# Performance work log

Measured on AMD Instinct MI355X. Metric: run time of the kernel, lower is better.

The kernel has to match this reference:

```python
"""One inference step of a 2-layer hybrid decoder trunk: layer 0 = gated DeltaNet (short causal conv on q/k/v, per-head decay, delta rule, chunked), layer 1 = RetNet multi-scale retention (chunkwise recurrent). Each layer: x + W_out( mixer(RMSNorm(x) W_in) * silu(gate) ). Final RMSNorm.

Inputs:
  x_prompt (BATCH, SEQ, D_MODEL), x_sample (DEC_BATCH, DEC_SEQ, D_MODEL)
  state_gdn_ssm  (N_LAYERS_A, DEC_BATCH, A_HEADS, A_DK, A_DV)   delta-rule state after PAST_LEN tokens
  state_gdn_conv (N_LAYERS_A, DEC_BATCH, CONV_W-1, A_CONV_CH)    last 3 pre-conv q|k|v rows
  state_ret      (N_LAYERS_B, DEC_BATCH, B_HEADS, B_DK, B_DV)   retention state after PAST_LEN tokens
  weights (see setup_inputs)
Output tuple:
  (y_prompt (BATCH,SEQ,D), y_sample (DEC_BATCH,DEC_SEQ,D),
   gdn_ssm_prompt (N_LAYERS_A,BATCH,A_HEADS,A_DK,A_DV), gdn_conv_prompt (N_LAYERS_A,BATCH,CONV_W-1,A_CONV_CH),
   ret_prompt (N_LAYERS_B,BATCH,B_HEADS,B_DK,B_DV),
   gdn_ssm_sample (N_LAYERS_A,DEC_BATCH,...), gdn_conv_sample (N_LAYERS_A,DEC_BATCH,...), ret_sample (N_LAYERS_B,DEC_BATCH,...))
"""
import math
import jax, jax.numpy as jnp
from jax import lax

D_MODEL = 1024
BATCH = 8
SEQ = 2048
DEPTH = 2
DEC_BATCH = 128
DEC_SEQ = 8
PAST_LEN = 16384

N_MIXERS = 2
N_LAYERS_A = (DEPTH + N_MIXERS - 1) // N_MIXERS
N_LAYERS_B = DEPTH // N_MIXERS

A_HEADS = 8
A_DK = 128
A_DV = 128
A_QK = A_HEADS * A_DK
A_VW = A_HEADS * A_DV
A_CONV_CH = 2 * A_QK + A_VW
CONV_W = 4
A_PROJ = A_CONV_CH + A_VW + 2 * A_HEADS

B_HEADS = 4
B_DK = 256
B_DV = 512
B_QK = B_HEADS * B_DK
B_VW = B_HEADS * B_DV
B_PROJ = 2 * B_QK + 2 * B_VW

CHUNK = 64
ROPE_BASE = 10000.0
EPS = 1e-6
F32 = jnp.float32


def _rmsnorm(x, w):
    xf = x.astype(F32)
    return xf * lax.rsqrt(jnp.mean(xf * xf, -1, keepdims=True) + EPS) * w.astype(F32)


def _l2norm(x):
    return x * lax.rsqrt(jnp.sum(x * x, -1, keepdims=True) + EPS)


def _chunk_size(L):
    return L if L <= CHUNK else math.gcd(L, CHUNK)


def _to_chunks(t, C):
    B, L = t.shape[:2]
    t = t.reshape((B, L // C, C) + t.shape[2:])
    return jnp.swapaxes(jnp.moveaxis(t, 1, 0), 2, 3)


def _from_chunks(o):
    n, B, H, C, d = o.shape
    return jnp.transpose(o, (1, 0, 3, 2, 4)).reshape(B, n * C, H, d)


def _short_conv(x, buf, w):
    L = x.shape[1]
    xe = jnp.concatenate([buf.astype(F32), x], axis=1)
    out = sum(xe[:, j:j + L] * w[j] for j in range(CONV_W))
    return jax.nn.silu(out), xe[:, L:]


def _gated_delta_chunked(q, k, v, beta, g, S0):
    '''S_t = a_t (I - b_t k_t k_t^T) S_{t-1} + b_t k_t v_t^T ; o_t = S_t^T q_t (exact, WY form per chunk).
    q,k (B,L,H,DK), v (B,L,H,DV), beta,g (B,L,H) with g = log a_t, S0 (B,H,DK,DV).'''
    L = q.shape[1]
    C = _chunk_size(L)
    dv = v.shape[-1]
    idx = jnp.arange(C)
    strict = idx[:, None] > idx[None, :]
    incl = idx[:, None] >= idx[None, :]
    eye = jnp.eye(C, dtype=F32)

    def step(S, inp):
        qc, kc, vc, bc, gc = inp
        G = jnp.cumsum(gc, axis=-1)
        diff = G[..., :, None] - G[..., None, :]
        dec = jnp.where(incl, jnp.exp(jnp.where(incl, diff, 0.0)), 0.0)
        kk = jnp.einsum('bhid,bhjd->bhij', kc, kc)
        low = jnp.where(strict, bc[..., :, None] * kk * dec, 0.0)
        eG = jnp.exp(G)
        rhs = jnp.concatenate([bc[..., None] * vc, (bc * eG)[..., None] * kc], axis=-1)
        sol = lax.linalg.triangular_solve(low + eye, rhs, left_side=True, lower=True,
                                          unit_diagonal=True)
        u = sol[..., :dv] - jnp.einsum('bhck,bhkv->bhcv', sol[..., dv:], S)
        qk = jnp.einsum('bhid,bhjd->bhij', qc, kc) * dec
        o = eG[..., None] * jnp.einsum('bhck,bhkv->bhcv', qc, S) + jnp.einsum('bhij,bhjv->bhiv', qk, u)
        S_new = (jnp.exp(G[..., -1])[..., None, None] * S
                 + jnp.einsum('bhck,bhcv->bhkv', kc * jnp.exp(G[..., -1:] - G)[..., None], u))
        return S_new, o

    xs = tuple(_to_chunks(t.astype(F32), C) for t in (q, k, v, beta, g))
    S, o = lax.scan(step, S0.astype(F32), xs)
    return _from_chunks(o), S


def _retention_chunked(q, k, v, S0):
    '''S_t = gamma_h S_{t-1} + k_t^T v_t ; o_t = q_t S_t, chunkwise recurrent form.
    q,k (B,L,H,DK), v (B,L,H,DV), S0 (B,H,DK,DV).'''
    L = q.shape[1]
    C = _chunk_size(L)
    lg = jnp.log(1.0 - 2.0 ** (-5.0 - jnp.arange(B_HEADS, dtype=F32)))
    idx = jnp.arange(C, dtype=F32)
    diff = idx[:, None] - idx[None, :]
    D = jnp.where(diff >= 0, jnp.exp(lg[:, None, None] * jnp.maximum(diff, 0.0)), 0.0)
    q_dec = jnp.exp(lg[:, None] * (idx + 1.0))
    k_dec = jnp.exp(lg[:, None] * (C - 1.0 - idx))
    s_dec = jnp.exp(lg * C)

    def step(S, inp):
        qc, kc, vc = inp
        qk = jnp.einsum('bhid,bhjd->bhij', qc, kc) * D
        o = (jnp.einsum('bhij,bhjv->bhiv', qk, vc)
             + q_dec[..., None] * jnp.einsum('bhck,bhkv->bhcv', qc, S))
        S_new = s_dec[:, None, None] * S + jnp.einsum('bhck,bhcv->bhkv', kc * k_dec[..., None], vc)
        return S_new, o

    xs = tuple(_to_chunks(t.astype(F32), C) for t in (q, k, v))
    S, o = lax.scan(step, S0.astype(F32), xs)
    return _from_chunks(o), S


def _rotary(x, pos0):
    L, d = x.shape[1], x.shape[-1]
    half = d // 2
    inv = 1.0 / (ROPE_BASE ** jnp.linspace(0.0, 1.0, half, dtype=F32))
    pos = pos0 + jnp.arange(L, dtype=F32)
    ang = pos[:, None] * inv[None, :]
    cos = jnp.cos(ang)[None, :, None, :]
    sin = jnp.sin(ang)[None, :, None, :]
    x1, x2 = x[..., :half], x[..., half:]
    return jnp.concatenate([x1 * cos - x2 * sin, x1 * sin + x2 * cos], axis=-1)


def _gdn_layer(x, S0, buf, norm_w, w_in, conv_w, a_log, dt_bias, onorm_w, w_out):
    B, L, _ = x.shape
    p = _rmsnorm(x, norm_w) @ w_in.astype(F32)
    mixed, z, b_raw, a_raw = jnp.split(
        p, [A_CONV_CH, A_CONV_CH + A_VW, A_CONV_CH + A_VW + A_HEADS], axis=-1)
    mixed, new_buf = _short_conv(mixed, buf, conv_w.astype(F32))
    q, k, v = jnp.split(mixed, [A_QK, 2 * A_QK], axis=-1)
    q = _l2norm(q.reshape(B, L, A_HEADS, A_DK)) * (A_DK ** -0.5)
    k = _l2norm(k.reshape(B, L, A_HEADS, A_DK))
    v = v.reshape(B, L, A_HEADS, A_DV)
    beta = jax.nn.sigmoid(b_raw)
    g = -jnp.exp(a_log.astype(F32)) * jax.nn.softplus(a_raw + dt_bias.astype(F32))
    o, S = _gated_delta_chunked(q, k, v, beta, g, S0)
    o = _rmsnorm(o, onorm_w) * jax.nn.silu(z.reshape(B, L, A_HEADS, A_DV))
    y = x + (o.reshape(B, L, A_VW) @ w_out.astype(F32)).astype(x.dtype)
    return y, S.astype(x.dtype), new_buf.astype(x.dtype)


def _ret_layer(x, pos0, S0, norm_w, w_in, onorm_w, w_out):
    B, L, _ = x.shape
    p = _rmsnorm(x, norm_w) @ w_in.astype(F32)
    q, k, v, gate = jnp.split(p, [B_QK, 2 * B_QK, 2 * B_QK + B_VW], axis=-1)
    q = _rotary(q.reshape(B, L, B_HEADS, B_DK), pos0)
    k = _rotary(k.reshape(B, L, B_HEADS, B_DK), pos0) * (B_DK ** -0.5)
    v = v.reshape(B, L, B_HEADS, B_DV)
    o, S = _retention_chunked(q, k, v, S0)
    o = _rmsnorm(o, onorm_w) * jax.nn.silu(gate.reshape(B, L, B_HEADS, B_DV))
    y = x + (o.reshape(B, L, B_VW) @ w_out.astype(F32)).astype(x.dtype)
    return y, S.astype(x.dtype)


def _trunk(x, pos0, gdn_S, gdn_conv, ret_S, norm_w, w_in_a, conv_w_a, a_log_a, dt_bias_a,
           onorm_a, w_out_a, w_in_b, onorm_b, w_out_b, final_norm_w):
    sa, ca, sb = [], [], []
    for i in range(DEPTH):
        j = i // N_MIXERS
        if i % N_MIXERS == 0:
            x, s, c = _gdn_layer(x, gdn_S[j], gdn_conv[j], norm_w[i], w_in_a[j], conv_w_a[j],
                                 a_log_a[j], dt_bias_a[j], onorm_a[j], w_out_a[j])
            sa.append(s)
            ca.append(c)
        else:
            x, s = _ret_layer(x, pos0, ret_S[j], norm_w[i], w_in_b[j], onorm_b[j], w_out_b[j])
            sb.append(s)
    y = _rmsnorm(x, final_norm_w).astype(x.dtype)
    return y, jnp.stack(sa), jnp.stack(ca), jnp.stack(sb)


def setup_inputs(seed: int = 0) -> dict:
    key = jax.random.key(seed)
    ks = jax.random.split(key, 16)
    nrm = jax.random.normal
    dt = jnp.exp(jax.random.uniform(ks[8], (N_LAYERS_A, A_HEADS), F32,
                                    math.log(1e-3), math.log(1e-1)))
    return {
        'x_prompt': nrm(ks[0], (BATCH, SEQ, D_MODEL), F32),
        'x_sample': nrm(ks[1], (DEC_BATCH, DEC_SEQ, D_MODEL), F32),
        'state_gdn_ssm': 0.1 * nrm(ks[2], (N_LAYERS_A, DEC_BATCH, A_HEADS, A_DK, A_DV), F32),
        'state_gdn_conv': nrm(ks[3], (N_LAYERS_A, DEC_BATCH, CONV_W - 1, A_CONV_CH), F32),
        'state_ret': 0.1 * nrm(ks[4], (N_LAYERS_B, DEC_BATCH, B_HEADS, B_DK, B_DV), F32),
        'norm_w': 1.0 + 0.02 * nrm(ks[5], (DEPTH, D_MODEL), F32),
        'w_in_a': nrm(ks[6], (N_LAYERS_A, D_MODEL, A_PROJ), F32) * D_MODEL ** -0.5,
        'conv_w_a': nrm(ks[7], (N_LAYERS_A, CONV_W, A_CONV_CH), F32) * CONV_W ** -0.5,
        'a_log_a': jnp.log(jax.random.uniform(ks[9], (N_LAYERS_A, A_HEADS), F32, 1.0, 16.0)),
        'dt_bias_a': dt + jnp.log(-jnp.expm1(-dt)),
        'onorm_a': 1.0 + 0.02 * nrm(ks[10], (N_LAYERS_A, A_DV), F32),
        'w_out_a': nrm(ks[11], (N_LAYERS_A, A_VW, D_MODEL), F32) * A_VW ** -0.5,
        'w_in_b': nrm(ks[12], (N_LAYERS_B, D_MODEL, B_PROJ), F32) * D_MODEL ** -0.5,
        'onorm_b': 1.0 + 0.02 * nrm(ks[13], (N_LAYERS_B, B_HEADS, B_DV), F32),
        'w_out_b': nrm(ks[14], (N_LAYERS_B, B_VW, D_MODEL), F32) * B_VW ** -0.5,
        'final_norm_w': 1.0 + 0.02 * nrm(ks[15], (D_MODEL,), F32),
    }


def reference(x_prompt, x_sample, state_gdn_ssm, state_gdn_conv, state_ret, norm_w, w_in_a,
              conv_w_a, a_log_a, dt_bias_a, onorm_a, w_out_a, w_in_b, onorm_b, w_out_b,
              final_norm_w):
    bp = x_prompt.shape[0]
    dtp = x_prompt.dtype
    z_sa = jnp.zeros((N_LAYERS_A, bp, A_HEADS, A_DK, A_DV), dtp)
    z_ca = jnp.zeros((N_LAYERS_A, bp, CONV_W - 1, A_CONV_CH), dtp)
    z_sb = jnp.zeros((N_LAYERS_B, bp, B_HEADS, B_DK, B_DV), dtp)
    y_prompt, sa_p, ca_p, sb_p = _trunk(x_prompt, 0.0, z_sa, z_ca, z_sb, norm_w, w_in_a,
                                        conv_w_a, a_log_a, dt_bias_a, onorm_a, w_out_a,
                                        w_in_b, onorm_b, w_out_b, final_norm_w)
    y_sample, sa_s, ca_s, sb_s = _trunk(x_sample, float(PAST_LEN), state_gdn_ssm, state_gdn_conv,
                                        state_ret, norm_w, w_in_a, conv_w_a, a_log_a,
                                        dt_bias_a, onorm_a, w_out_a, w_in_b, onorm_b,
                                        w_out_b, final_norm_w)
    return (y_prompt, y_sample, sa_p, ca_p, sb_p, sa_s, ca_s, sb_s)
```

## Files before the change

kernel.hip:

```cpp
#include <hip/hip_runtime.h>
#include <hip/hip_cooperative_groups.h>
#include <cstdio>
namespace cg = cooperative_groups;

#define DI __device__ __forceinline__
#define LAS __attribute__((address_space(3)))
typedef unsigned short bf16_t;
typedef short bf16x8 __attribute__((ext_vector_type(8)));
typedef float f32x2 __attribute__((ext_vector_type(2)));
typedef float f32x4 __attribute__((ext_vector_type(4)));
typedef float f32x16 __attribute__((ext_vector_type(16)));
typedef unsigned u32x2 __attribute__((ext_vector_type(2)));
typedef unsigned u32x4 __attribute__((ext_vector_type(4)));
typedef __bf16 bf2_t __attribute__((ext_vector_type(2)));

constexpr int T_TOK = 17408, T_PR = 16384, DM = 1024;
constexpr int LDP0 = 4352, LDP1 = 6144;
constexpr int NPH = 13;
#ifndef PROBE_MASK
#define PROBE_MASK 0
#endif
constexpr size_t SMEM_BYTES = 153600;

constexpr size_t WS_WTA = 0;
// ... 601 lines not shown
DI void gdn_sample_item(const Params& p, int item, unsigned char* smem) {
    float* raw = (float*)smem;
    float* nwT = raw + 3072;
    float* qeT = nwT + 1024;
    float* kdT = qeT + 1024;
    float* u0 = kdT + 1024;
    float* lowm = u0 + 1024;
    float* qkm = lowm + 64;
    float* Gs = qkm + 64;
    float* part = Gs + 32;
    const bf16_t* P0 = (const bf16_t*)(p.ws + WS_P0);
    int tid_ = threadIdx.x; asm volatile("" : "+v"(tid_));
    const int tid = tid_, lane = tid & 63, wid = tid >> 6;
    const int h = item & 7, b = item >> 3, tok0 = T_PR + b * 8;
#pragma unroll
    for (int m = 0; m < 6; ++m) {
        const int e = tid + 512 * m, row = e / 384, c3 = e - row * 384, sec = c3 >> 7, col = sec * 1024 + h * 128 + (c3 & 127);
        float o = 0.f;
#pragma unroll
        for (int j = 0; j < 4; ++j) { const int tr = row - 3 + j;
            const float x = tr >= 0 ? bf2f(P0[(size_t)(tok0 + tr) * LDP0 + col]) : p.st_conv[(size_t)(b * 3 + (3 + tr)) * 3072 + col];
            o += x * p.conv_w[j * 3072 + col]; }
        raw[sec * 1024 + row * 128 + (c3 & 127)] = silu_f(o);
    }
    if (tid < 8) {
        const float braw = bf2f(P0[(size_t)(tok0 + tid) * LDP0 + 4096 + h]), araw = bf2f(P0[(size_t)(tok0 + tid) * LDP0 + 4104 + h]);
        const float xx = araw + p.dt_bias[h]; const float sp = xx > 20.f ? xx : log1pf(expf(xx));
        Gs[16 + tid] = -expf(p.a_log[h]) * sp;
        Gs[8 + tid] = 1.f / (1.f + expf(-braw));
    }
    lds_barrier();
    { float q0 = raw[wid * 128 + lane], q1 = raw[wid * 128 + 64 + lane], k0 = raw[1024 + wid * 128 + lane], k1 = raw[1024 + wid * 128 + 64 + lane];
      const float sq = wave_sum(q0 * q0 + q1 * q1), sk = wave_sum(k0 * k0 + k1 * k1);
      const float cq = rsqrtf(sq + 1e-6f) * 0.08838834764831845f, ck = rsqrtf(sk + 1e-6f);
      raw[wid * 128 + lane] = q0 * cq; raw[wid * 128 + 64 + lane] = q1 * cq; raw[1024 + wid * 128 + lane] = k0 * ck; raw[1024 + wid * 128 + 64 + lane] = k1 * ck; }
    if (tid == 0) { float a = 0.f; for (int i = 0; i < 8; ++i) { a += Gs[16 + i]; Gs[i] = a; } }
    lds_barrier();
    if (tid < 8) Gs[24 + tid] = expf(Gs[tid]);
    { const int i = wid; const float ki0 = raw[1024 + i * 128 + lane], ki1 = raw[1024 + i * 128 + 64 + lane], qi0 = raw[i * 128 + lane], qi1 = raw[i * 128 + 64 + lane];
      for (int j = 0; j <= i; ++j) { const float kj0 = raw[1024 + j * 128 + lane], kj1 = raw[1024 + j * 128 + 64 + lane];
          const float kk = wave_sum(ki0 * kj0 + ki1 * kj1), qk = wave_sum(qi0 * kj0 + qi1 * kj1);
          const float dec = expf(Gs[i] - Gs[j]);
          if (lane == 0) { lowm[i * 8 + j] = (j < i) ? Gs[8 + i] * kk * dec : 0.f; qkm[i * 8 + j] = qk * dec; } } }
    lds_barrier();
    if (tid < 256) {
        const int isk = tid >> 7, cc = tid & 127; float sol[8];
#pragma unroll
        for (int i = 0; i < 8; ++i) { float r = Gs[8 + i] * (isk ? Gs[24 + i] * raw[1024 + i * 128 + cc] : raw[2048 + i * 128 + cc]);
#pragma unroll
            for (int j = 0; j < i; ++j) r -= lowm[i * 8 + j] * sol[j];
            sol[i] = r; }
#pragma unroll
        for (int i = 0; i < 8; ++i) { if (isk) nwT[cc * 8 + i] = -sol[i]; else u0[i * 128 + cc] = sol[i]; }
    } else {
        const int t2 = tid - 256, which = t2 >> 7, d = t2 & 127;
#pragma unroll
        for (int i = 0; i < 8; ++i) { if (which == 0) qeT[d * 8 + i] = raw[i * 128 + d] * Gs[24 + i]; else kdT[d * 8 + i] = raw[1024 + i * 128 + d] * expf(Gs[7] - Gs[i]); }
    }
    lds_barrier();
    const int dv = tid & 127, qt = tid >> 7;
    const float* S0 = p.st_gdn + (size_t)item * 16384;
    float pu[8], po[8];
#pragma unroll
    for (int c = 0; c < 8; ++c) { pu[c] = 0.f; po[c] = 0.f; }
#pragma unroll 1
    for (int r0 = 0; r0 < 32; r0 += 16) {
        float sv[16];
#pragma unroll
        for (int r = 0; r < 16; ++r) sv[r] = S0[(32 * qt + r0 + r) * 128 + dv];
#pragma unroll
        for (int r = 0; r < 16; ++r) { const int dk = 32 * qt + r0 + r;
            const f32x4 w0 = *(const f32x4*)(nwT + dk * 8), w1 = *(const f32x4*)(nwT + dk * 8 + 4), e0 = *(const f32x4*)(qeT + dk * 8), e1 = *(const f32x4*)(qeT + dk * 8 + 4);
            const float s = sv[r];
            pu[0] += w0.x * s; pu[1] += w0.y * s; pu[2] += w0.z * s; pu[3] += w0.w * s; pu[4] += w1.x * s; pu[5] += w1.y * s; pu[6] += w1.z * s; pu[7] += w1.w * s;
            po[0] += e0.x * s; po[1] += e0.y * s; po[2] += e0.z * s; po[3] += e0.w * s; po[4] += e1.x * s; po[5] += e1.y * s; po[6] += e1.z * s; po[7] += e1.w * s; }
    }
#pragma unroll
    for (int c = 0; c < 8; ++c) { part[(qt * 8 + c) * 128 + dv] = pu[c]; part[4096 + (qt * 8 + c) * 128 + dv] = po[c]; }
    lds_barrier();
    float u[8];
#pragma unroll
    for (int c = 0; c < 8; ++c) u[c] = u0[c * 128 + dv] + part[c * 128 + dv] + part[(8 + c) * 128 + dv] + part[(16 + c) * 128 + dv] + part[(24 + c) * 128 + dv];
    if (qt == 0) {
        bf16_t* oraw = (bf16_t*)(p.ws + WS_ORAW);
#pragma unroll
        for (int c = 0; c < 8; ++c) { float o = part[4096 + c * 128 + dv] + part[4096 + (8 + c) * 128 + dv] + part[4096 + (16 + c) * 128 + dv] + part[4096 + (24 + c) * 128 + dv];
#pragma unroll
            for (int j = 0; j <= c; ++j) o += qkm[c * 8 + j] * u[j];
            oraw[(size_t)(tok0 + c) * 1024 + h * 128 + dv] = f2bf(o); }
    }
    { const float dl = Gs[24 + 7]; float* So = p.out + O_GSS + (size_t)item * 16384;
#pragma unroll 1
      for (int r0 = 0; r0 < 32; r0 += 16) {
          float sv[16];
#pragma unroll
          for (int r = 0; r < 16; ++r) sv[r] = S0[(32 * qt + r0 + r) * 128 + dv];
#pragma unroll
          for (int r = 0; r < 16; ++r) { const int dk = 32 * qt + r0 + r; const f32x4 k0 = *(const f32x4*)(kdT + dk * 8), k1 = *(const f32x4*)(kdT + dk * 8 + 4);
              So[dk * 128 + dv] = dl * sv[r] + k0.x * u[0] + k0.y * u[1] + k0.z * u[2] + k0.w * u[3] + k1.x * u[4] + k1.y * u[5] + k1.z * u[6] + k1.w * u[7]; }
      } }
    lds_barrier();
}
DI void phase_gdn_scan(const Params& p, unsigned char* smem) {
    const int nscan = 64;
    if ((int)blockIdx.x < nscan) {
        _Pragma("unroll") for (int rp = 0; rp <= ((PROBE_MASK >> 13) & 1); ++rp)
        for (int bh = blockIdx.x; bh < 64; bh += nscan) gdn_scan_prompt(p, bh, smem);
    } else {
        _Pragma("unroll") for (int rp = 0; rp <= ((PROBE_MASK >> 14) & 1); ++rp)
        for (int item = blockIdx.x - nscan; item < 1024; item += gridDim.x - nscan) gdn_sample_item(p, item, smem);
    }
}

DI void phase_gdn_gate(const Params& p) {
    const int lane = threadIdx.x & 63, gw = blockIdx.x * 8 + (threadIdx.x >> 6), nw = gridDim.x * 8;
    const bf16_t* oraw = (const bf16_t*)(p.ws + WS_ORAW); const bf16_t* P0 = (const bf16_t*)(p.ws + WS_P0); bf16_t* og = (bf16_t*)(p.ws + WS_OG);
    for (int tok = gw; tok < T_TOK; tok += nw) {
        const u32x4 a0 = *(const u32x4*)(oraw + (size_t)tok * 1024 + 16 * lane), a1 = *(const u32x4*)(oraw + (size_t)tok * 1024 + 16 * lane + 8);
        const u32x4 z0 = *(const u32x4*)(P0 + (size_t)tok * LDP0 + 3072 + 16 * lane), z1 = *(const u32x4*)(P0 + (size_t)tok * LDP0 + 3072 + 16 * lane + 8);
        float o[16], z[16];
        const unsigned au[8] = {a0.x, a0.y, a0.z, a0.w, a1.x, a1.y, a1.z, a1.w}, zu[8] = {z0.x, z0.y, z0.z, z0.w, z1.x, z1.y, z1.z, z1.w};
        float ss = 0.f;
#pragma unroll
        for (int i = 0; i < 8; ++i) { o[2 * i] = bflo(au[i]); o[2 * i + 1] = bfhi(au[i]); z[2 * i] = bflo(zu[i]); z[2 * i + 1] = bfhi(zu[i]); ss += o[2 * i] * o[2 * i] + o[2 * i + 1] * o[2 * i + 1]; }
        ss += __shfl_xor(ss, 1); ss += __shfl_xor(ss, 2); ss += __shfl_xor(ss, 4);
        const float rstd = rsqrtf(ss * (1.f / 128.f) + 1e-6f);
        const int d0 = (16 * lane) & 127;
        unsigned r[8];
#pragma unroll
        for (int i = 0; i < 8; ++i) { const float v0 = o[2 * i] * rstd * p.onorm_a[d0 + 2 * i] * silu_f(z[2 * i]), v1 = o[2 * i + 1] * rstd * p.onorm_a[d0 + 2 * i + 1] * silu_f(z[2 * i + 1]); r[i] = pk_bf16(v0, v1); }
        *(u32x4*)(og + (size_t)tok * 1024 + 16 * lane) = (u32x4){r[0], r[1], r[2], r[3]};
        *(u32x4*)(og + (size_t)tok * 1024 + 16 * lane + 8) = (u32x4){r[4], r[5], r[6], r[7]};
    }
}

DI float ret_lg(int h) { return log1pf(-exp2f(-5.f - (float)h)); }
DI void rot_angle(double pos, double inv, float& sn, float& cs) {
    const double rev = pos * inv * 0.15915494309189535; const float fr = (float)(rev - rint(rev));
    sincosf(fr * 6.283185307179586f, &sn, &cs);
}
DI void phase_ret_prep(const Params& p, unsigned char* smem) {
    bf16_t* qr = (bf16_t*)smem;
    bf16_t* kr = qr + 64 * 264;
    bf16_t* vs = kr + 64 * 264;
    const bf16_t* P1 = (const bf16_t*)(p.ws + WS_P1);
    const f32x2* tabR = (const f32x2*)(p.ws + WS_TABR); const f32x2* tabC = (const f32x2*)(p.ws + WS_TABC);
    const int tid = opaque_tid(), lane = tid & 63, wid = tid >> 6, hh = lane >> 5, l31 = lane & 31;
    for (int item = blockIdx.x; item < 1024; item += gridDim.x) {
        const int n = item & 31, h = (item >> 5) & 3, b = item >> 7;
        const int tok0 = b * 2048 + n * 64;
        const float lg = ret_lg(h);
        unsigned char* blk = p.ws + WS_ROP + (size_t)item * ROP_STRIDE;
        bf16_t* o_qd = (bf16_t*)blk; bf16_t* o_kdT = o_qd + 16384; bf16_t* o_qkD = o_kdT + 16384; bf16_t* o_vT = o_qkD + 4096;
        u32x4 vreg[8];
#pragma unroll
        for (int m = 0; m < 8; ++m) { const int e = tid + 512 * m, row = (e >> 5) & 63, c8 = (e & 31) * 8, half = e >> 11;
            vreg[m] = *(const u32x4*)(P1 + (size_t)(tok0 + row) * LDP1 + 2048 + h * 512 + half * 256 + c8); }
#pragma unroll
        for (int m = 0; m < 2; ++m) {
            const int e = tid + 512 * m, row = e >> 4, i0 = (e & 15) * 8;
            const bf16_t* src = P1 + (size_t)(tok0 + row) * LDP1 + h * 256 + i0;
            const u32x4 q1 = *(const u32x4*)src, q2 = *(const u32x4*)(src + 128), k1 = *(const u32x4*)(src + 1024), k2 = *(const u32x4*)(src + 1152);
            const unsigned q1u[4] = {q1.x, q1.y, q1.z, q1.w}, q2u[4] = {q2.x, q2.y, q2.z, q2.w}, k1u[4] = {k1.x, k1.y, k1.z, k1.w}, k2u[4] = {k2.x, k2.y, k2.z, k2.w};
            float qa[8], qb[8], ka[8], kb[8];
#pragma unroll
            for (int j = 0; j < 8; ++j) {
                const f32x2 tr = tabR[row * 128 + i0 + j], tc = tabC[n * 128 + i0 + j];
                const float cs = tc.x * tr.x - tc.y * tr.y, sn = tc.y * tr.x + tc.x * tr.y;
                const float x1 = (j & 1) ? bfhi(q1u[j >> 1]) : bflo(q1u[j >> 1]), x2 = (j & 1) ? bfhi(q2u[j >> 1]) : bflo(q2u[j >> 1]);
                const float y1 = (j & 1) ? bfhi(k1u[j >> 1]) : bflo(k1u[j >> 1]), y2 = (j & 1) ? bfhi(k2u[j >> 1]) : bflo(k2u[j >> 1]);
                qa[j] = x1 * cs - x2 * sn; qb[j] = x1 * sn + x2 * cs;
                ka[j] = (y1 * cs - y2 * sn) * 0.0625f; kb[j] = (y1 * sn + y2 * cs) * 0.0625f;
            }
            const float qdec = expf(lg * (float)(row + 1));
            u32x4 w;
            w.x = pk_bf16(qa[0], qa[1]); w.y = pk_bf16(qa[2], qa[3]); w.z = pk_bf16(qa[4], qa[5]); w.w = pk_bf16(qa[6], qa[7]); *(u32x4*)(qr + row * 264 + i0) = w;
            w.x = pk_bf16(qb[0], qb[1]); w.y = pk_bf16(qb[2], qb[3]); w.z = pk_bf16(qb[4], qb[5]); w.w = pk_bf16(qb[6], qb[7]); *(u32x4*)(qr + row * 264 + 128 + i0) = w;
            w.x = pk_bf16(ka[0], ka[1]); w.y = pk_bf16(ka[2], ka[3]); w.z = pk_bf16(ka[4], ka[5]); w.w = pk_bf16(ka[6], ka[7]); *(u32x4*)(kr + row * 264 + i0) = w;
            w.x = pk_bf16(kb[0], kb[1]); w.y = pk_bf16(kb[2], kb[3]); w.z = pk_bf16(kb[4], kb[5]); w.w = pk_bf16(kb[6], kb[7]); *(u32x4*)(kr + row * 264 + 128 + i0) = w;
            { u32x2 w0, w1; bf16_t* fp = o_qd + ((((row >> 5) * 16 + (i0 >> 4)) * 64 + (row & 31)) << 3) + ((i0 >> 3) & 1) * 4;
              w0.x = pk_bf16(qa[0] * qdec, qa[1] * qdec); w0.y = pk_bf16(qa[2] * qdec, qa[3] * qdec); w1.x = pk_bf16(qa[4] * qdec, qa[5] * qdec); w1.y = pk_bf16(qa[6] * qdec, qa[7] * qdec);
              *(u32x2*)fp = w0; *(u32x2*)(fp + 32 * 8) = w1;
              w0.x = pk_bf16(qb[0] * qdec, qb[1] * qdec); w0.y = pk_bf16(qb[2] * qdec, qb[3] * qdec); w1.x = pk_bf16(qb[4] * qdec, qb[5] * qdec); w1.y = pk_bf16(qb[6] * qdec, qb[7] * qdec);
              *(u32x2*)(fp + 8 * 64 * 8) = w0; *(u32x2*)(fp + 8 * 64 * 8 + 32 * 8) = w1; }
        }
#pragma unroll
        for (int m = 0; m < 8; ++m) { const int e = tid + 512 * m, row = (e >> 5) & 63, c8 = (e & 31) * 8, half = e >> 11;
            *(u32x4*)(vs + half * (64 * 264) + row * 264 + c8) = vreg[m]; }
        lds_barrier();
        if (wid < 4) {
            const int ti = wid >> 1, tj = wid & 1;
            f32x16 acc;
#pragma unroll
            for (int i = 0; i < 16; ++i) acc[i] = 0.f;
            if (ti >= tj) {
#pragma unroll 4
                for (int ksp = 0; ksp < 16; ++ksp)
                    acc = MFMA32(ld16(qr + (32 * ti + l31) * 264 + 16 * ksp + 8 * hh), ld16(kr + (32 * tj + l31) * 264 + 16 * ksp + 8 * hh), acc);
            }
            const int col = 32 * tj + l31;
#pragma unroll
            for (int i = 0; i < 16; ++i) { const int row = 32 * ti + crow(i, hh);
                o_qkD[((((row >> 5) * 4 + (col >> 4)) * 64 + (row & 31) + 32 * ((col >> 3) & 1)) << 3) + (col & 7)] = f2bf(row >= col ? acc[i] * __expf(lg * (float)(row - col)) : 0.f); }
        } else {
            const int dk = tid - 256;
#pragma unroll
            for (int i0 = 0; i0 < 64; i0 += 8) { float v[8];
#pragma unroll
                for (int j = 0; j < 8; ++j) v[j] = bf2f(kr[(i0 + j) * 264 + dk]) * __expf(lg * (float)(63 - i0 - j));
                u32x4 w; w.x = pk_bf16(v[0], v[1]); w.y = pk_bf16(v[2], v[3]); w.z = pk_bf16(v[4], v[5]); w.w = pk_bf16(v[6], v[7]);
                *(u32x4*)(o_kdT + ((((dk >> 5) * 4 + (i0 >> 4)) * 64 + (dk & 31) + 32 * ((i0 >> 3) & 1)) << 3)) = w; }
        }
#pragma unroll
        for (int m = 0; m < 8; ++m) { const int e = tid + 512 * m, dv = e & 511, i0 = (e >> 9) * 8; unsigned short v[8];
            const bf16_t* vp = vs + (dv >> 8) * (64 * 264) + (dv & 255);
#pragma unroll
            for (int j = 0; j < 8; ++j) v[j] = vp[(i0 + j) * 264];
            u32x4 w; w.x = v[0] | ((unsigned)v[1] << 16); w.y = v[2] | ((unsigned)v[3] << 16); w.z = v[4] | ((unsigned)v[5] << 16); w.w = v[6] | ((unsigned)v[7] << 16);
            *(u32x4*)(o_vT + ((((dv >> 5) * 4 + (i0 >> 4)) * 64 + (dv & 31) + 32 * ((i0 >> 3) & 1)) << 3)) = w; }
        lds_barrier();
    }
}

DI void ret_scan_prompt(const Params& p, int item, unsigned char* smem) {
    LAS unsigned char* lds = (LAS unsigned char*)smem;
    const int tid = opaque_tid(), lane = tid & 63, wid = __builtin_amdgcn_readfirstlane(tid >> 6), hh = lane >> 5, l31 = lane & 31;
    const int half = item & 1, bh = item >> 1, h = bh & 3, b = bh >> 2, s = half * 8 + wid;
    const float sdec = expf(ret_lg(h) * 64.f);
    const unsigned char* gblk = p.ws + WS_ROP + (size_t)bh * 32 * ROP_STRIDE;
    bf16_t* oraw = (bf16_t*)(p.ws + WS_ORAW);
    LAS unsigned char* base = lds + lane * 16;
    f32x16 S[8];
#pragma unroll
    for (int t = 0; t < 8; ++t)
#pragma unroll
        for (int i = 0; i < 16; ++i) S[t][i] = 0.f;
    unsigned voff16 = lane * 16; asm volatile("" : "+v"(voff16));
#define RET_CP(goff, loff, npc) do { _Pragma("unroll") for (int i_ = 0; i_ < (npc); ++i_) { const int pc_ = wid + 8 * i_; \
        __builtin_amdgcn_global_load_lds((const unsigned*)((g_ + (goff) + pc_ * 1024) + voff16), (LAS unsigned*)(lds + (loff) + pc_ * 1024), 16, 0, 0); } } while (0)
#define RET_DMA_A(n) do { const unsigned char* g_ = gblk + (size_t)(n) * ROP_STRIDE; RET_CP(0, 0, 4); RET_CP(65536, 32768, 1); RET_CP(73728 + half * 32768, 73728 + ((n) & 1) * 32768, 4); } while (0)
#define RET_DMA_B(n) do { const unsigned char* g_ = gblk + (size_t)(n) * ROP_STRIDE; RET_CP(32768, 40960, 4); } while (0)
    lds_barrier();
    RET_DMA_A(0);
    asm volatile("s_waitcnt vmcnt(0)" ::: "memory"); lds_barrier();
    for (int n = 0; n < 32; ++n) {
        RET_DMA_B(n);
        f32x16 O[2];
#pragma unroll
        for (int rt = 0; rt < 2; ++rt)
#pragma unroll
            for (int i = 0; i < 16; ++i) O[rt][i] = 0.f;
        const int voff = 73728 + (n & 1) * 32768 + wid * 4096;
#pragma unroll
        for (int t = 0; t < 8; ++t)
#pragma unroll
            for (int s2 = 0; s2 < 2; ++s2) {
                const bf16x8 sb = packB(S[t], s2);
#pragma unroll
                for (int rt = 0; rt < 2; ++rt) O[rt] = MFMA32(LDSV((rt * 16 + 2 * t + s2) * 1024), sb, O[rt]);
                if (s2 == 1 && (t & 1)) __builtin_amdgcn_sched_barrier(0);
            }
#pragma unroll
        for (int rt = 0; rt < 2; ++rt)
#pragma unroll
            for (int kc = 0; kc < 2 * rt + 2; ++kc) O[rt] = MFMA32(LDSV(32768 + (rt * 4 + kc) * 1024), LDSV(voff + kc * 1024), O[rt]);
        const size_t tok0 = (size_t)b * 2048 + n * 64;
#pragma unroll
        for (int rt = 0; rt < 2; ++rt)
#pragma unroll
            for (int i = 0; i < 16; ++i) oraw[(tok0 + 32 * rt + crow(i, hh)) * 2048 + h * 512 + 32 * s + l31] = f2bf(O[rt][i]);
        asm volatile("s_waitcnt vmcnt(0)" ::: "memory"); lds_barrier();
        if (n + 1 < 32) RET_DMA_A(n + 1);
        bf16x8 Vb[4];
#pragma unroll
        for (int kc = 0; kc < 4; ++kc) Vb[kc] = LDSV(voff + kc * 1024);
#pragma unroll
        for (int t = 0; t < 8; ++t) {
#pragma unroll
            for (int i = 0; i < 16; ++i) S[t][i] *= sdec;
#pragma unroll
            for (int kc = 0; kc < 4; ++kc) S[t] = MFMA32(LDSV(40960 + (t * 4 + kc) * 1024), Vb[kc], S[t]);
            if (t & 1) __builtin_amdgcn_sched_barrier(0);
        }
        asm volatile("s_waitcnt vmcnt(0)" ::: "memory"); lds_barrier();
    }
#undef RET_CP
#undef RET_DMA_A
#undef RET_DMA_B
    float* so = p.out + O_RP + (size_t)bh * 131072;
#pragma unroll
    for (int t = 0; t < 8; ++t)
#pragma unroll
        for (int i = 0; i < 16; ++i) so[(32 * t + crow(i, hh)) * 512 + 32 * s + l31] = S[t][i];
}
DI void ret_sample_item(const Params& p, int item, unsigned char* smem) {
    float* qT = (float*)smem;
    float* kT = qT + 2048;
    float* qraw = kT + 2048;
    float* kraw = qraw + 2048;
    float* qkm = kraw + 2048;
    const bf16_t* P1 = (const bf16_t*)(p.ws + WS_P1);
    int tid_ = threadIdx.x; asm volatile("" : "+v"(tid_));
    const int tid = tid_, lane = tid & 63, wid = tid >> 6;
    const int h = item & 3, b = item >> 2, tok0 = T_PR + b * 8;
    const float lg = ret_lg(h);
#pragma unroll
    for (int m = 0; m < 2; ++m) {
        const int e = tid + 512 * m, row = e >> 7, i = e & 127;
        const f32x2 tsv = ((const f32x2*)(p.ws + WS_TABS))[row * 128 + i]; const float cs = tsv.x, sn = tsv.y;
        const bf16_t* src = P1 + (size_t)(tok0 + row) * LDP1 + h * 256 + i;
        const float x1 = bf2f(src[0]), x2 = bf2f(src[128]), y1 = bf2f(src[1024]), y2 = bf2f(src[1152]);
        const float qa = x1 * cs - x2 * sn, qb = x1 * sn + x2 * cs, ka = (y1 * cs - y2 * sn) * 0.0625f, kb = (y1 * sn + y2 * cs) * 0.0625f;
        const float qdec = expf(lg * (float)(row + 1)), kdec = expf(lg * (float)(7 - row));
        qraw[row * 256 + i] = qa; qraw[row * 256 + 128 + i] = qb; kraw[row * 256 + i] = ka; kraw[row * 256 + 128 + i] = kb;
        qT[i * 8 + row] = qa * qdec; qT[(128 + i) * 8 + row] = qb * qdec; kT[i * 8 + row] = ka * kdec; kT[(128 + i) * 8 + row] = kb * kdec;
    }
    lds_barrier();
    { const int i = wid;
      for (int j = 0; j <= i; ++j) { float a = 0.f;
#pragma unroll
          for (int q = 0; q < 4; ++q) a += qraw[i * 256 + lane + 64 * q] * kraw[j * 256 + lane + 64 * q];
          a = wave_sum(a);
          if (lane == 0) qkm[i * 8 + j] = a * expf(lg * (float)(i - j)); } }
    lds_barrier();
    float* red = (float*)(smem + 40960);
    float* vsh = (float*)(smem + 106496);
    const int dv4 = tid & 127, dkq = tid >> 7;
    f32x4 v[8], ao[8];
#pragma unroll
    for (int c = 0; c < 8; ++c) { const u32x2 vv = *(const u32x2*)(P1 + (size_t)(tok0 + c) * LDP1 + 2048 + h * 512 + 4 * dv4);
        v[c] = (f32x4){bflo(vv.x), bfhi(vv.x), bflo(vv.y), bfhi(vv.y)}; ao[c] = (f32x4){0.f, 0.f, 0.f, 0.f};
        if (dkq == 0) *(f32x4*)(vsh + c * 512 + 4 * dv4) = v[c]; }
    const float sdec = expf(lg * 8.f);
    const float* S0 = p.st_ret + (size_t)item * 131072 + 4 * dv4; float* So = p.out + O_RS + (size_t)item * 131072 + 4 * dv4;
#pragma unroll 1
    for (int dk0 = 64 * dkq; dk0 < 64 * dkq + 64; dk0 += 16) {
        f32x4 sv[16];
#pragma unroll
        for (int r = 0; r < 16; ++r) sv[r] = __builtin_nontemporal_load((const f32x4*)(S0 + (size_t)(dk0 + r) * 512));
#pragma unroll
        for (int r = 0; r < 16; ++r) { const int dk = dk0 + r;
            const f32x4 q0 = *(const f32x4*)(qT + dk * 8), q1 = *(const f32x4*)(qT + dk * 8 + 4), k0 = *(const f32x4*)(kT + dk * 8), k1 = *(const f32x4*)(kT + dk * 8 + 4);
            const f32x4 s = sv[r];
            ao[0] += q0.x * s; ao[1] += q0.y * s; ao[2] += q0.z * s; ao[3] += q0.w * s; ao[4] += q1.x * s; ao[5] += q1.y * s; ao[6] += q1.z * s; ao[7] += q1.w * s;
            const f32x4 sn = sdec * s + k0.x * v[0] + k0.y * v[1] + k0.z * v[2] + k0.w * v[3] + k1.x * v[4] + k1.y * v[5] + k1.z * v[6] + k1.w * v[7];
            __builtin_nontemporal_store(sn, (f32x4*)(So + (size_t)dk * 512)); }
    }
#pragma unroll
    for (int c = 0; c < 8; ++c) *(f32x4*)(red + (dkq * 8 + c) * 512 + 4 * dv4) = ao[c];
    lds_barrier();
    bf16_t* oraw = (bf16_t*)(p.ws + WS_ORAW);
    { const int dv = tid; float vc[8];
#pragma unroll
      for (int c = 0; c < 8; ++c) vc[c] = vsh[c * 512 + dv];
#pragma unroll
      for (int c = 0; c < 8; ++c) { float o = red[c * 512 + dv] + red[(8 + c) * 512 + dv] + red[(16 + c) * 512 + dv] + red[(24 + c) * 512 + dv];
#pragma unroll
          for (int j = 0; j <= c; ++j) o += qkm[c * 8 + j] * vc[j];
          oraw[(size_t)(tok0 + c) * 2048 + h * 512 + dv] = f2bf(o); } }
    lds_barrier();
}
DI void phase_ret_scan(const Params& p, unsigned char* smem) {
    const int nscan = 64;
    if ((int)blockIdx.x < nscan) {
        _Pragma("unroll") for (int rp = 0; rp <= ((PROBE_MASK >> 15) & 1); ++rp)
        for (int item = blockIdx.x; item < 64; item += nscan) ret_scan_prompt(p, item, smem);
    } else {
        _Pragma("unroll") for (int rp = 0; rp <= ((PROBE_MASK >> 16) & 1); ++rp)
        for (int item = blockIdx.x - nscan; item < 512; item += gridDim.x - nscan) ret_sample_item(p, item, smem);
    }
}

DI void phase_ret_gate(const Params& p) {
    const int lane = threadIdx.x & 63, gw = blockIdx.x * 8 + (threadIdx.x >> 6), nw = gridDim.x * 8;
    const bf16_t* oraw = (const bf16_t*)(p.ws + WS_ORAW); const bf16_t* P1 = (const bf16_t*)(p.ws + WS_P1); bf16_t* og = (bf16_t*)(p.ws + WS_OG);
    for (int tok = gw; tok < T_TOK; tok += nw) {
        float o[32]; float ss = 0.f;
#pragma unroll
        for (int q = 0; q < 4; ++q) { const u32x4 a = *(const u32x4*)(oraw + (size_t)tok * 2048 + 32 * lane + 8 * q); const unsigned au[4] = {a.x, a.y, a.z, a.w};
#pragma unroll
            for (int i = 0; i < 4; ++i) { o[8 * q + 2 * i] = bflo(au[i]); o[8 * q + 2 * i + 1] = bfhi(au[i]); ss += o[8 * q + 2 * i] * o[8 * q + 2 * i] + o[8 * q + 2 * i + 1] * o[8 * q + 2 * i + 1]; } }
        ss = row16_sum(ss);
        const float rstd = rsqrtf(ss * (1.f / 512.f) + 1e-6f);
        const float* wn = p.onorm_b + 32 * lane;
#pragma unroll
        for (int q = 0; q < 4; ++q) { const u32x4 g = *(const u32x4*)(P1 + (size_t)tok * LDP1 + 4096 + 32 * lane + 8 * q); const unsigned gu[4] = {g.x, g.y, g.z, g.w}; unsigned r[4];
#pragma unroll
            for (int i = 0; i < 4; ++i) { const float v0 = o[8 * q + 2 * i] * rstd * wn[8 * q + 2 * i] * silu_f(bflo(gu[i])), v1 = o[8 * q + 2 * i + 1] * rstd * wn[8 * q + 2 * i + 1] * silu_f(bfhi(gu[i])); r[i] = pk_bf16(v0, v1); }
            *(u32x4*)(og + (size_t)tok * 2048 + 32 * lane + 8 * q) = (u32x4){r[0], r[1], r[2], r[3]}; }
    }
}

DI void phase_norm1(const Params& p) {
    const int lane = threadIdx.x & 63, gw = blockIdx.x * 8 + (threadIdx.x >> 6), nw = gridDim.x * 8;
    float* x1 = (float*)(p.ws + WS_X1); const float* part = (const float*)(p.ws + WS_PART1); bf16_t* out = (bf16_t*)(p.ws + WS_XN); const float* w = p.norm_w + 1024;
    for (int tok = gw; tok < T_TOK; tok += nw) {
        f32x4 v[4]; float ss = 0.f;
#pragma unroll
        for (int i = 0; i < 4; ++i) { const int c = 4 * lane + 256 * i;
            if (tok < T_PR) v[i] = *(const f32x4*)(x1 + (size_t)tok * 1024 + c);
            else { const size_t o = (size_t)(tok - T_PR) * 1024 + c; v[i] = *(const f32x4*)(p.xs + o);
#pragma unroll
                for (int s = 0; s < 4; ++s) v[i] += *(const f32x4*)(part + (size_t)s * 1048576 + o);
                *(f32x4*)(x1 + (size_t)tok * 1024 + c) = v[i]; }
            ss += v[i].x * v[i].x + v[i].y * v[i].y + v[i].z * v[i].z + v[i].w * v[i].w; }
        ss = wave_sum(ss);
        const float rstd = rsqrtf(ss * (1.f / 1024.f) + 1e-6f);
#pragma unroll
        for (int i = 0; i < 4; ++i) { const f32x4 ww = *(const f32x4*)(w + 4 * lane + 256 * i);
            u32x2 o; o.x = pk_bf16(v[i].x * rstd * ww.x, v[i].y * rstd * ww.y); o.y = pk_bf16(v[i].z * rstd * ww.z, v[i].w * rstd * ww.w);
            *(u32x2*)(out + (size_t)tok * 1024 + 4 * lane + 256 * i) = o; }
    }
}

DI void phase_final(const Params& p) {
    const int lane = threadIdx.x & 63, gw = blockIdx.x * 8 + (threadIdx.x >> 6), nw = gridDim.x * 8;
    const float* x2 = (const float*)(p.ws + WS_X2);
    for (int tok = gw; tok < T_TOK; tok += nw) {
        f32x4 v[4]; float ss = 0.f;
#pragma unroll
        for (int i = 0; i < 4; ++i) { const int c = 4 * lane + 256 * i;
            if (tok < T_PR) v[i] = *(const f32x4*)(x2 + (size_t)tok * 1024 + c);
            else { const size_t o = (size_t)(tok - T_PR) * 1024 + c; v[i] = *(const f32x4*)((const float*)(p.ws + WS_X1) + (size_t)tok * 1024 + c);
#pragma unroll
                for (int s = 0; s < 8; ++s) v[i] += *(const f32x4*)((const float*)(p.ws + WS_PART2) + (size_t)s * 1048576 + o); }
            ss += v[i].x * v[i].x + v[i].y * v[i].y + v[i].z * v[i].z + v[i].w * v[i].w; }
        ss = wave_sum(ss);
        const float rstd = rsqrtf(ss * (1.f / 1024.f) + 1e-6f);
#pragma unroll
        for (int i = 0; i < 4; ++i) { const f32x4 ww = *(const f32x4*)(p.fnorm_w + 4 * lane + 256 * i);
            *(f32x4*)(p.out + O_Y + (size_t)tok * 1024 + 4 * lane + 256 * i) = (f32x4){v[i].x * rstd * ww.x, v[i].y * rstd * ww.y, v[i].z * rstd * ww.z, v[i].w * rstd * ww.w}; }
    }
}

__global__ void __launch_bounds__(512) hybrid_fwd(Params p) {
    extern __shared__ __attribute__((aligned(16))) unsigned char smem[];
    cg::grid_group grid = cg::this_grid();
    volatile LAS unsigned* xst = (volatile LAS unsigned*)((LAS unsigned char*)smem + SMEM_XB);
// ... 84 lines not shown
```

Measured before the change: 1.288 ms.

## Load retention V directly from projection output into LDS, drop vT staging

The retention prep phase no longer loads V rows, transposes them through LDS and writes a fragment-ordered vT copy to workspace. Instead the prompt scan DMAs raw V rows straight from the projection buffer into LDS and assembles MFMA B-fragments with strided 16-bit LDS reads. This removes a global write and re-read of V plus the LDS transpose in prep, at the cost of more scalar LDS loads, and likely bank conflicts, inside the scan's inner loop.

Measured after the change: 1.258 ms. 2.4% less time.

```diff
diff --git a/kernel.hip b/kernel.hip
--- a/kernel.hip
+++ b/kernel.hip
@@ -777,10 +777,6 @@
         const float lg = ret_lg(h);
         unsigned char* blk = p.ws + WS_ROP + (size_t)item * ROP_STRIDE;
         bf16_t* o_qd = (bf16_t*)blk; bf16_t* o_kdT = o_qd + 16384; bf16_t* o_qkD = o_kdT + 16384; bf16_t* o_vT = o_qkD + 4096;
-        u32x4 vreg[8];
-#pragma unroll
-        for (int m = 0; m < 8; ++m) { const int e = tid + 512 * m, row = (e >> 5) & 63, c8 = (e & 31) * 8, half = e >> 11;
-            vreg[m] = *(const u32x4*)(P1 + (size_t)(tok0 + row) * LDP1 + 2048 + h * 512 + half * 256 + c8); }
 #pragma unroll
         for (int m = 0; m < 2; ++m) {
             const int e = tid + 512 * m, row = e >> 4, i0 = (e & 15) * 8;
@@ -809,9 +805,6 @@
               w0.x = pk_bf16(qb[0] * qdec, qb[1] * qdec); w0.y = pk_bf16(qb[2] * qdec, qb[3] * qdec); w1.x = pk_bf16(qb[4] * qdec, qb[5] * qdec); w1.y = pk_bf16(qb[6] * qdec, qb[7] * qdec);
               *(u32x2*)(fp + 8 * 64 * 8) = w0; *(u32x2*)(fp + 8 * 64 * 8 + 32 * 8) = w1; }
         }
-#pragma unroll
-        for (int m = 0; m < 8; ++m) { const int e = tid + 512 * m, row = (e >> 5) & 63, c8 = (e & 31) * 8, half = e >> 11;
-            *(u32x4*)(vs + half * (64 * 264) + row * 264 + c8) = vreg[m]; }
         lds_barrier();
         if (wid < 4) {
             const int ti = wid >> 1, tj = wid & 1;
@@ -836,13 +829,6 @@
                 u32x4 w; w.x = pk_bf16(v[0], v[1]); w.y = pk_bf16(v[2], v[3]); w.z = pk_bf16(v[4], v[5]); w.w = pk_bf16(v[6], v[7]);
                 *(u32x4*)(o_kdT + ((((dk >> 5) * 4 + (i0 >> 4)) * 64 + (dk & 31) + 32 * ((i0 >> 3) & 1)) << 3)) = w; }
         }
-#pragma unroll
-        for (int m = 0; m < 8; ++m) { const int e = tid + 512 * m, dv = e & 511, i0 = (e >> 9) * 8; unsigned short v[8];
-            const bf16_t* vp = vs + (dv >> 8) * (64 * 264) + (dv & 255);
-#pragma unroll
-            for (int j = 0; j < 8; ++j) v[j] = vp[(i0 + j) * 264];
-            u32x4 w; w.x = v[0] | ((unsigned)v[1] << 16); w.y = v[2] | ((unsigned)v[3] << 16); w.z = v[4] | ((unsigned)v[5] << 16); w.w = v[6] | ((unsigned)v[7] << 16);
-            *(u32x4*)(o_vT + ((((dv >> 5) * 4 + (i0 >> 4)) * 64 + (dv & 31) + 32 * ((i0 >> 3) & 1)) << 3)) = w; }
         lds_barrier();
     }
 }
@@ -861,9 +847,13 @@
 #pragma unroll
         for (int i = 0; i < 16; ++i) S[t][i] = 0.f;
     unsigned voff16 = lane * 16; asm volatile("" : "+v"(voff16));
+    unsigned vrow_off = (lane >> 5) * (LDP1 * 2) + (lane & 31) * 16; asm volatile("" : "+v"(vrow_off));
 #define RET_CP(goff, loff, npc) do { _Pragma("unroll") for (int i_ = 0; i_ < (npc); ++i_) { const int pc_ = wid + 8 * i_; \
         __builtin_amdgcn_global_load_lds((const unsigned*)((g_ + (goff) + pc_ * 1024) + voff16), (LAS unsigned*)(lds + (loff) + pc_ * 1024), 16, 0, 0); } } while (0)
-#define RET_DMA_A(n) do { const unsigned char* g_ = gblk + (size_t)(n) * ROP_STRIDE; RET_CP(0, 0, 4); RET_CP(65536, 32768, 1); RET_CP(73728 + half * 32768, 73728 + ((n) & 1) * 32768, 4); } while (0)
+#define RET_DMA_V(n) do { const unsigned char* gv_ = (const unsigned char*)(p.ws + WS_P1) + ((size_t)(b * 2048 + (n) * 64) * LDP1 + 2048 + h * 512 + half * 256) * 2; \
+        _Pragma("unroll") for (int i_ = 0; i_ < 4; ++i_) { const int pc_ = wid + 8 * i_; \
+        __builtin_amdgcn_global_load_lds((const unsigned*)((gv_ + (size_t)pc_ * (2 * LDP1 * 2)) + vrow_off), (LAS unsigned*)(lds + 73728 + ((n) & 1) * 32768 + pc_ * 1024), 16, 0, 0); } } while (0)
+#define RET_DMA_A(n) do { const unsigned char* g_ = gblk + (size_t)(n) * ROP_STRIDE; RET_CP(0, 0, 4); RET_CP(65536, 32768, 1); RET_DMA_V(n); } while (0)
 #define RET_DMA_B(n) do { const unsigned char* g_ = gblk + (size_t)(n) * ROP_STRIDE; RET_CP(32768, 40960, 4); } while (0)
     lds_barrier();
     RET_DMA_A(0);
@@ -875,7 +865,10 @@
         for (int rt = 0; rt < 2; ++rt)
 #pragma unroll
             for (int i = 0; i < 16; ++i) O[rt][i] = 0.f;
-        const int voff = 73728 + (n & 1) * 32768 + wid * 4096;
+        const LAS unsigned short* vcol = (const LAS unsigned short*)(lds + 73728 + (n & 1) * 32768 + (wid * 32 + l31) * 2 + hh * (8 * 512));
+#define RET_VFRAG(kc) ({ const LAS unsigned short* q_ = vcol + (kc) * (16 * 256); \
+        u32x4 w_; w_.x = q_[0] | ((unsigned)q_[256] << 16); w_.y = q_[512] | ((unsigned)q_[768] << 16); w_.z = q_[1024] | ((unsigned)q_[1280] << 16); w_.w = q_[1536] | ((unsigned)q_[1792] << 16); \
+        __builtin_bit_cast(bf16x8, w_); })
 #pragma unroll
         for (int t = 0; t < 8; ++t)
 #pragma unroll
@@ -886,9 +879,9 @@
                 if (s2 == 1 && (t & 1)) __builtin_amdgcn_sched_barrier(0);
             }
 #pragma unroll
-        for (int rt = 0; rt < 2; ++rt)
-#pragma unroll
-            for (int kc = 0; kc < 2 * rt + 2; ++kc) O[rt] = MFMA32(LDSV(32768 + (rt * 4 + kc) * 1024), LDSV(voff + kc * 1024), O[rt]);
+        for (int kc = 0; kc < 4; ++kc) { const bf16x8 vb = RET_VFRAG(kc);
+#pragma unroll
+            for (int rt = (kc >> 1); rt < 2; ++rt) O[rt] = MFMA32(LDSV(32768 + (rt * 4 + kc) * 1024), vb, O[rt]); }
         const size_t tok0 = (size_t)b * 2048 + n * 64;
 #pragma unroll
         for (int rt = 0; rt < 2; ++rt)
@@ -898,7 +891,7 @@
         if (n + 1 < 32) RET_DMA_A(n + 1);
         bf16x8 Vb[4];
 #pragma unroll
-        for (int kc = 0; kc < 4; ++kc) Vb[kc] = LDSV(voff + kc * 1024);
+        for (int kc = 0; kc < 4; ++kc) Vb[kc] = RET_VFRAG(kc);
 #pragma unroll
         for (int t = 0; t < 8; ++t) {
 #pragma unroll
@@ -909,6 +902,8 @@
         }
         asm volatile("s_waitcnt vmcnt(0)" ::: "memory"); lds_barrier();
     }
+#undef RET_VFRAG
+#undef RET_DMA_V
 #undef RET_CP
 #undef RET_DMA_A
 #undef RET_DMA_B
```
